# Optimization experiments

Hardware: AMD Instinct MI355X
Metric: run time of the kernel (lower is better)

## Reference

```python
"""Hybrid streaming-encoder trunk: DEPTH interleaved residual layers.

Layer i uses token mixer (i mod 3) alone, then a channel mixer:
  0: multi-scale causal pooling mixer (PoolFormer style, windows 2/4/8/16)
  1: stick-breaking attention with per-head QK RMS-norm (no positional encoding)
  2: S5 complex-diagonal state-space layer (ZOH, associative scan) + GELU/GLU
Every layer: x += mixer(rmsnorm(x)); x += conv_ffn(rmsnorm(x)), where conv_ffn is a
gated MLP with a causal depthwise width-3 convolution over positions between the
up-projection and the SiLU gate.
All mixers are causal per frame (strictly stronger than chunk-causal with CHUNK=64).

Input  x: (BATCH, SEQ, D_MODEL) float32
Output  : (BATCH, SEQ, D_MODEL)
"""
import math
import jax, jax.numpy as jnp
from jax import lax

D_MODEL = 2048
BATCH = 4
SEQ = 2048
DEPTH = 4

N_MIXERS = 3
N_POOL_LAYERS = (DEPTH + 2) // 3
N_SB_LAYERS = (DEPTH + 1) // 3
N_SSM_LAYERS = DEPTH // 3

POOL_WINDOWS = (2, 4, 8, 16)
N_POOL_GROUPS = len(POOL_WINDOWS)
POOL_GROUP_DIM = D_MODEL // N_POOL_GROUPS

SB_HEAD_DIM = 128
SB_HEADS = D_MODEL // SB_HEAD_DIM
Q_BLOCK = 128

SSM_GROUP_CH = 16
SSM_GROUPS = D_MODEL // SSM_GROUP_CH
SSM_STATE = 64
SSM_DT_MIN = 1e-3
SSM_DT_MAX = 1e-1

D_FF = 5632
CONV_WIDTH = 3

RMS_EPS = 1e-6


def rms_norm(x, g):
    xf = x.astype(jnp.float32)
    y = xf * lax.rsqrt(jnp.mean(xf * xf, axis=-1, keepdims=True) + RMS_EPS)
    return (y * g.astype(jnp.float32)).astype(x.dtype)


def multiscale_pool_mixer(h, w, b, scale):
    bsz, seq, _ = h.shape
    hf = h.astype(jnp.float32).reshape(bsz, seq, N_POOL_GROUPS, POOL_GROUP_DIM)
    cs = jnp.cumsum(hf, axis=1)
    cs = jnp.concatenate([jnp.zeros_like(cs[:, :1]), cs], axis=1)
    t = jnp.arange(seq)[:, None]
    win = jnp.array(POOL_WINDOWS, dtype=jnp.int32)[None, :]
    lo = jnp.maximum(t + 1 - win, 0)
    cnt = (t + 1 - lo).astype(jnp.float32)
    grp = jnp.arange(N_POOL_GROUPS)[None, :]
    lower = cs[:, lo, grp]
    mean = (cs[:, 1:] - lower) / cnt[None, :, :, None]
    pooled = mean - hf
    y = jnp.einsum('bsgc,gcd->bsgd', pooled, w.astype(jnp.float32))
    y = y.reshape(bsz, seq, D_MODEL) + b.astype(jnp.float32)
    return (y * scale.astype(jnp.float32)).astype(h.dtype)


def stick_breaking_attention(h, w_qkv, q_gain, k_gain, w_o):
    bsz, seq, _ = h.shape
    qkv = (h @ w_qkv).reshape(bsz, seq, 3, SB_HEADS, SB_HEAD_DIM)
    q = rms_norm(qkv[:, :, 0], q_gain).astype(jnp.float32).transpose(0, 2, 1, 3)
    k = rms_norm(qkv[:, :, 1], k_gain).astype(jnp.float32).transpose(0, 2, 1, 3)
    v = qkv[:, :, 2].transpose(0, 2, 1, 3)
    inv_sqrt_d = 1.0 / math.sqrt(SB_HEAD_DIM)
    outs = []
    for blk in range(seq // Q_BLOCK):
        q0 = blk * Q_BLOCK
        kv_len = q0 + Q_BLOCK
        qb = q[:, :, q0:kv_len]
        kb = k[:, :, :kv_len]
        vb = v[:, :, :kv_len]
        z = jnp.einsum('bhqd,bhkd->bhqk', qb, kb) * inv_sqrt_d
        t_idx = q0 + jnp.arange(Q_BLOCK)[:, None]
        s_idx = jnp.arange(kv_len)[None, :]
        mask = s_idx < t_idx
        log_beta = jax.nn.log_sigmoid(z)
        log_1m_beta = jnp.where(mask, jax.nn.log_sigmoid(-z), 0.0)
        log_remain = lax.cumsum(log_1m_beta, axis=3, reverse=True) - log_1m_beta
        attn = jnp.where(mask, jnp.exp(log_beta + log_remain), 0.0)
        outs.append(jnp.einsum('bhqk,bhkd->bhqd', attn.astype(vb.dtype), vb))
    o = jnp.concatenate(outs, axis=2)
    o = o.transpose(0, 2, 1, 3).reshape(bsz, seq, D_MODEL)
    return o @ w_o


def _ssm_combine(e1, e2):
    a1r, a1i, b1r, b1i = e1
    a2r, a2i, b2r, b2i = e2
    return (a2r * a1r - a2i * a1i,
            a2r * a1i + a2i * a1r,
            a2r * b1r - a2i * b1i + b2r,
            a2r * b1i + a2i * b1r + b2i)


def s5_mixer(h, lam_re, lam_im, log_step, b_re, b_im, c_re, c_im, d_skip, w_glu, b_glu):
    bsz, seq, _ = h.shape
    u = h.astype(jnp.float32).reshape(bsz, seq, SSM_GROUPS, SSM_GROUP_CH)
    lr = lam_re.astype(jnp.float32)
    li = lam_im.astype(jnp.float32)
    step = jnp.exp(log_step.astype(jnp.float32))[:, None]
    mag = jnp.exp(lr * step)
    lb_re = mag * jnp.cos(li * step)
    lb_im = mag * jnp.sin(li * step)
    den = lr * lr + li * li
    f_re = ((lb_re - 1.0) * lr + lb_im * li) / den
    f_im = (lb_im * lr - (lb_re - 1.0) * li) / den
    br = b_re.astype(jnp.float32)
    bi = b_im.astype(jnp.float32)
    bb_re = f_re[..., None] * br - f_im[..., None] * bi
    bb_im = f_re[..., None] * bi + f_im[..., None] * br
    bu_re = jnp.einsum('bsgh,gph->bsgp', u, bb_re)
    bu_im = jnp.einsum('bsgh,gph->bsgp', u, bb_im)
    a_re = jnp.broadcast_to(lb_re, bu_re.shape)
    a_im = jnp.broadcast_to(lb_im, bu_im.shape)
    _, _, xs_re, xs_im = lax.associative_scan(_ssm_combine, (a_re, a_im, bu_re, bu_im), axis=1)
    y = (jnp.einsum('bsgp,ghp->bsgh', xs_re, c_re.astype(jnp.float32))
         - jnp.einsum('bsgp,ghp->bsgh', xs_im, c_im.astype(jnp.float32))
         + d_skip.astype(jnp.float32).reshape(SSM_GROUPS, SSM_GROUP_CH) * u)
    y = jax.nn.gelu(y.reshape(bsz, seq, D_MODEL)).astype(h.dtype)
    gv = y @ w_glu + b_glu
    val, gate = jnp.split(gv, 2, axis=-1)
    return val * jax.nn.sigmoid(gate)


def conv_ffn(h, w_up, conv_w, conv_b, w_down):
    seq = h.shape[1]
    up = h @ w_up
    padded = jnp.pad(up, ((0, 0), (CONV_WIDTH - 1, 0), (0, 0)))
    c = conv_b + sum(conv_w[j] * padded[:, j:j + seq] for j in range(CONV_WIDTH))
    val, gate = jnp.split(c, 2, axis=-1)
    return (jax.nn.silu(gate) * val) @ w_down


def setup_inputs(seed: int = 0) -> dict:
    key = jax.random.key(seed)
    ks = jax.random.split(key, 26)
    f32 = jnp.float32
    nrm = lambda k, shape, s: jax.random.normal(k, shape, f32) * s
    lam_im_base = jnp.pi * jnp.arange(SSM_STATE, dtype=f32)
    return {
        "x": jax.random.normal(ks[0], (BATCH, SEQ, D_MODEL), f32),
        "norm_mix_g": 1.0 + nrm(ks[1], (DEPTH, D_MODEL), 0.02),
        "norm_ffn_g": 1.0 + nrm(ks[2], (DEPTH, D_MODEL), 0.02),
        "pool_w": nrm(ks[3], (N_POOL_LAYERS, N_POOL_GROUPS, POOL_GROUP_DIM, POOL_GROUP_DIM), POOL_GROUP_DIM ** -0.5),
        "pool_b": nrm(ks[4], (N_POOL_LAYERS, D_MODEL), 0.01),
        "pool_scale": 1.0 + nrm(ks[5], (N_POOL_LAYERS, D_MODEL), 0.02),
        "sb_w_qkv": nrm(ks[6], (N_SB_LAYERS, D_MODEL, 3 * D_MODEL), D_MODEL ** -0.5),
        "sb_q_gain": 1.0 + nrm(ks[7], (N_SB_LAYERS, SB_HEAD_DIM), 0.02),
        "sb_k_gain": 1.0 + nrm(ks[8], (N_SB_LAYERS, SB_HEAD_DIM), 0.02),
        "sb_w_o": nrm(ks[9], (N_SB_LAYERS, D_MODEL, D_MODEL), D_MODEL ** -0.5),
        "ssm_lam_re": -0.5 + nrm(ks[10], (N_SSM_LAYERS, SSM_GROUPS, SSM_STATE), 0.01),
        "ssm_lam_im": lam_im_base + nrm(ks[11], (N_SSM_LAYERS, SSM_GROUPS, SSM_STATE), 0.01),
        "ssm_log_step": jax.random.uniform(ks[12], (N_SSM_LAYERS, SSM_GROUPS), f32,
                                           math.log(SSM_DT_MIN), math.log(SSM_DT_MAX)),
        "ssm_b_re": nrm(ks[13], (N_SSM_LAYERS, SSM_GROUPS, SSM_STATE, SSM_GROUP_CH), (2 * SSM_GROUP_CH) ** -0.5),
        "ssm_b_im": nrm(ks[14], (N_SSM_LAYERS, SSM_GROUPS, SSM_STATE, SSM_GROUP_CH), (2 * SSM_GROUP_CH) ** -0.5),
        "ssm_c_re": nrm(ks[15], (N_SSM_LAYERS, SSM_GROUPS, SSM_GROUP_CH, SSM_STATE), (2 * SSM_STATE) ** -0.5),
        "ssm_c_im": nrm(ks[16], (N_SSM_LAYERS, SSM_GROUPS, SSM_GROUP_CH, SSM_STATE), (2 * SSM_STATE) ** -0.5),
        "ssm_d": nrm(ks[17], (N_SSM_LAYERS, D_MODEL), 1.0),
        "ssm_w_glu": nrm(ks[18], (N_SSM_LAYERS, D_MODEL, 2 * D_MODEL), D_MODEL ** -0.5),
        "ssm_b_glu": nrm(ks[19], (N_SSM_LAYERS, 2 * D_MODEL), 0.01),
        "ffn_w_up": nrm(ks[20], (DEPTH, D_MODEL, 2 * D_FF), D_MODEL ** -0.5),
        "ffn_conv_w": nrm(ks[21], (DEPTH, CONV_WIDTH, 2 * D_FF), CONV_WIDTH ** -0.5),
        "ffn_conv_b": nrm(ks[22], (DEPTH, 2 * D_FF), 0.01),
        "ffn_w_down": nrm(ks[23], (DEPTH, D_FF, D_MODEL), D_FF ** -0.5),
    }


def reference(x, norm_mix_g, norm_ffn_g, pool_w, pool_b, pool_scale,
              sb_w_qkv, sb_q_gain, sb_k_gain, sb_w_o,
              ssm_lam_re, ssm_lam_im, ssm_log_step, ssm_b_re, ssm_b_im,
              ssm_c_re, ssm_c_im, ssm_d, ssm_w_glu, ssm_b_glu,
              ffn_w_up, ffn_conv_w, ffn_conv_b, ffn_w_down):
    for i in range(DEPTH):
        kind = i % N_MIXERS
        j = i // N_MIXERS
        h = rms_norm(x, norm_mix_g[i])
        if kind == 0:
            m = multiscale_pool_mixer(h, pool_w[j], pool_b[j], pool_scale[j])
        elif kind == 1:
            m = stick_breaking_attention(h, sb_w_qkv[j], sb_q_gain[j], sb_k_gain[j], sb_w_o[j])
        else:
            m = s5_mixer(h, ssm_lam_re[j], ssm_lam_im[j], ssm_log_step[j], ssm_b_re[j], ssm_b_im[j],
                         ssm_c_re[j], ssm_c_im[j], ssm_d[j], ssm_w_glu[j], ssm_b_glu[j])
        x = x + m
        x = x + conv_ffn(rms_norm(x, norm_ffn_g[i]), ffn_w_up[i], ffn_conv_w[i], ffn_conv_b[i], ffn_w_down[i])
    return x
```

## Files before the change

kernel.hip:

```cpp
#include <hip/hip_runtime.h>
#include <hip/hip_cooperative_groups.h>
#include <cstdio>
#include <cstdint>
namespace cg = cooperative_groups;

#ifndef MK_MULTI
#define MK_MULTI 0
#endif

#define LAS __attribute__((address_space(3)))
typedef unsigned short bf16_t;
typedef short bf16x8 __attribute__((ext_vector_type(8)));
typedef float f32x2 __attribute__((ext_vector_type(2)));
typedef float f32x4 __attribute__((ext_vector_type(4)));
typedef float f32x16 __attribute__((ext_vector_type(16)));
typedef unsigned u32x2 __attribute__((ext_vector_type(2)));
typedef unsigned u32x4 __attribute__((ext_vector_type(4)));
typedef __bf16 bf16x2_t __attribute__((ext_vector_type(2)));

constexpr int DM = 2048, NB = 4, SEQ = 2048, MTOK = NB * SEQ, DFF = 5632, DFF2 = 2 * DFF, DEPTH = 4;
constexpr int NHEAD = 16, HD = 128, SSM_G = 128, SSM_P = 64, SSM_H = 16;
constexpr float RMS_EPS = 1e-6f;
constexpr int NTHR = 512, NWAVE = 8;

// ... 308 lines not shown
    for (int i = 0; i < 16; ++i) { const int kk = 4 * i + kq_; f32x4 t = v[i];
        if (gain) t = t * gain[k0 + kk];
        LAS float* s = scr + kk * 65 + nn; s[0] = t[0]; s[1] = t[1]; s[2] = t[2]; s[3] = t[3]; }
    asm volatile("s_waitcnt lgkmcnt(0)" ::: "memory");
    const int c = lane & 7;
#pragma unroll
    for (int j = 0; j < 8; ++j) { const int n = (lane >> 3) + 8 * j; const LAS float* s = scr + (8 * c) * 65 + n;
        u32x4 o; o.x = pk2(s[0 * 65], s[1 * 65]); o.y = pk2(s[2 * 65], s[3 * 65]); o.z = pk2(s[4 * 65], s[5 * 65]); o.w = pk2(s[6 * 65], s[7 * 65]);
        *(u32x4*)(WT + (size_t)(drow0 + n) * K + k0 + 8 * c) = o; }
    asm volatile("s_waitcnt lgkmcnt(0)" ::: "memory");
}
__device__ __forceinline__ int pair_row(int n0, int H) { const int gsel = n0 >= H ? 1 : 0, nn = n0 - gsel * H; return (nn >> 7) * 256 + gsel * 128 + (nn & 127); }
__device__ __forceinline__ bool tr_matrix(int& it, const float* W, int K, int N, bf16_t* WT, int drow_base, int pairH, const float* gain, LAS float* scr, int lane) {
    const int nb = N / 64, cnt = (K / 64) * nb;
    if (it >= cnt) { it -= cnt; return false; }
    const int kb = it / nb, n0 = (it % nb) * 64;
    tr_item(W, K, N, WT, kb * 64, n0, drow_base + (pairH ? pair_row(n0, pairH) : n0), gain, scr, lane);
    return true;
}

__device__ __forceinline__ void norm_row(const float* __restrict__ xrow, const float* __restrict__ g, bf16_t* __restrict__ orow, int lane) {
    f32x4 v[8]; float s = 0.f;
#pragma unroll
    for (int j = 0; j < 8; ++j) { v[j] = ((const f32x4*)xrow)[lane + 64 * j]; s += (v[j][0] * v[j][0] + v[j][1] * v[j][1]) + (v[j][2] * v[j][2] + v[j][3] * v[j][3]); }
    const float rstd = 1.0f / sqrtf(wave_sum(s) * (1.0f / DM) + RMS_EPS);
#pragma unroll
    for (int j = 0; j < 8; ++j) { const f32x4 gv = ((const f32x4*)g)[lane + 64 * j]; const f32x4 o = v[j] * rstd * gv;
        u32x2 w; w.x = pk2(o[0], o[1]); w.y = pk2(o[2], o[3]); ((u32x2*)orow)[lane + 64 * j] = w; }
}
__device__ __forceinline__ void norm_phase(const float* x, const float* g, bf16_t* hn, int gw, int ngw, int lane) {
    for (int m = gw; m < MTOK; m += ngw) norm_row(x + (size_t)m * DM, g, hn + (size_t)m * DM, lane);
}

__device__ __forceinline__ f32x4 ldx4(const float* x, const bf16_t* x16, size_t idx) {
    if (x16) { const u32x2 w = *(const u32x2*)(x16 + idx); return (f32x4){bflo(w.x), bfhi(w.x), bflo(w.y), bfhi(w.y)}; }
    return *(const f32x4*)(x + idx);
}
__device__ __forceinline__ void pool_phase(const float* __restrict__ x, const bf16_t* __restrict__ x16, const float* __restrict__ g, const float* rsq, bf16_t* __restrict__ pooled, LAS unsigned char* lds, int tid, int wid, int lane, int bid) {
    LAS float* rs = (LAS float*)lds;
    for (int chunk = bid; chunk < MTOK / 32; chunk += gridDim.x) {
        const int t0 = chunk * 32, bstart = (t0 / SEQ) * SEQ;
        for (int i = wid; i < 47; i += NWAVE) { const int r = t0 - 15 + i; float val = 0.f;
            if (r >= bstart && rsq) val = rstd_of(wave_sum(lane < 32 ? rsq[(size_t)r * 64 + lane] : 0.f));
            else if (r >= bstart) { float s = 0.f; const f32x4* xr = (const f32x4*)(x + (size_t)r * DM);
#pragma unroll
                for (int j = 0; j < 8; ++j) { const f32x4 v = xr[lane + 64 * j]; s += (v[0] * v[0] + v[1] * v[1]) + (v[2] * v[2] + v[3] * v[3]); }
                val = 1.0f / sqrtf(wave_sum(s) * (1.0f / DM) + RMS_EPS); }
            if (lane == 0) rs[i] = val; }
        __syncthreads();
        const int c = tid * 4, w = 2 << (c >> 9);
        const f32x4 gv = *(const f32x4*)(g + c);
        f32x4 S = {0.f, 0.f, 0.f, 0.f};
        for (int j = 1; j < w; ++j) { const int r = t0 - j; if (r >= bstart) S += ldx4(x, x16, (size_t)r * DM + c) * rs[15 - j]; }
        for (int tt = 0; tt < 32; ++tt) { const int r = t0 + tt;
            const f32x4 h = ldx4(x, x16, (size_t)r * DM + c) * rs[15 + tt];
            S += h;
            const int tin = r - bstart; const float inv = 1.0f / (float)(tin + 1 < w ? tin + 1 : w);
            const f32x4 p = (S * inv - h) * gv;
            u32x2 o; o.x = pk2(p[0], p[1]); o.y = pk2(p[2], p[3]); *(u32x2*)(pooled + (size_t)r * DM + c) = o;
            const int ro = r - w + 1; if (ro >= bstart) S -= ldx4(x, x16, (size_t)ro * DM + c) * rs[ro - (t0 - 15)]; }
        __syncthreads();
    }
}

__device__ __forceinline__ void convfix_phase(const float* __restrict__ halo, const float* __restrict__ cw, const float* __restrict__ cb, bf16_t* __restrict__ act, int gtid, int ngt) {
    constexpr int NQ = DFF / 4, NCHUNK = MTOK / 128;
    for (int item = gtid; item < NCHUNK * 2 * NQ; item += ngt) {
        const int c = item / (2 * NQ), r = (item / NQ) & 1, f = (item % NQ) * 4, vcol = (f >> 7) * 256 + (f & 127);
        const bool first = ((c * 128) % SEQ) == 0;
        const float* hc = halo + (size_t)(c * 4) * DFF2 + vcol; const float* hp = hc - (size_t)4 * DFF2;
        const f32x4 z = {0.f, 0.f, 0.f, 0.f};
        const f32x4 v0 = *(const f32x4*)(hc + (size_t)r * DFF2), g0 = *(const f32x4*)(hc + (size_t)r * DFF2 + 128);
        f32x4 v1, g1, v2, g2;
        if (r == 1) { v1 = *(const f32x4*)(hc); g1 = *(const f32x4*)(hc + 128); if (first) { v2 = z; g2 = z; } else { v2 = *(const f32x4*)(hp + (size_t)3 * DFF2); g2 = *(const f32x4*)(hp + (size_t)3 * DFF2 + 128); } }
        else if (first) { v1 = z; g1 = z; v2 = z; g2 = z; }
        else { v1 = *(const f32x4*)(hp + (size_t)3 * DFF2); g1 = *(const f32x4*)(hp + (size_t)3 * DFF2 + 128); v2 = *(const f32x4*)(hp + (size_t)2 * DFF2); g2 = *(const f32x4*)(hp + (size_t)2 * DFF2 + 128); }
        const f32x4 cv = *(const f32x4*)(cb + f) + *(const f32x4*)(cw + f) * v2 + *(const f32x4*)(cw + DFF2 + f) * v1 + *(const f32x4*)(cw + 2 * DFF2 + f) * v0;
        const f32x4 cg = *(const f32x4*)(cb + DFF + f) + *(const f32x4*)(cw + DFF + f) * g2 + *(const f32x4*)(cw + DFF2 + DFF + f) * g1 + *(const f32x4*)(cw + 2 * DFF2 + DFF + f) * g0;
        u32x2 w; w.x = pk2(cg[0] * fast_sigmoid(cg[0]) * cv[0], cg[1] * fast_sigmoid(cg[1]) * cv[1]); w.y = pk2(cg[2] * fast_sigmoid(cg[2]) * cv[2], cg[3] * fast_sigmoid(cg[3]) * cv[3]);
        *(u32x2*)(act + (size_t)(c * 128 + r) * DFF + f) = w;
    }
}

__device__ __forceinline__ void convfix_tile(const float* __restrict__ halo, const float* __restrict__ cw, const float* __restrict__ cb, bf16_t* __restrict__ act, int pm, int tid) {
    constexpr int NQ = DFF / 4;
    const int cA = 2 * pm; const bool first = ((cA * 128) % SEQ) == 0;
    for (int q = tid; q < NQ; q += NTHR) {
        const int f = q * 4, vcol = (f >> 7) * 256 + (f & 127);
        const float* hA = halo + (size_t)(cA * 4) * DFF2 + vcol; const float* hP = first ? hA : hA - (size_t)4 * DFF2; const float* hB = hA + (size_t)4 * DFF2;
        f32x4 c[2][4];
#pragma unroll
        for (int part = 0; part < 2; ++part) {
            const int po = part * DFF, ho = part * 128;
            const f32x4 w0 = *(const f32x4*)(cw + po + f), w1 = *(const f32x4*)(cw + DFF2 + po + f), w2 = *(const f32x4*)(cw + 2 * DFF2 + po + f), bb = *(const f32x4*)(cb + po + f);
            f32x4 u[8];
#pragma unroll
            for (int k = 0; k < 2; ++k) {
                u[k] = *(const f32x4*)(hP + (size_t)(2 + k) * DFF2 + ho); u[2 + k] = *(const f32x4*)(hA + (size_t)k * DFF2 + ho);
                u[4 + k] = *(const f32x4*)(hA + (size_t)(2 + k) * DFF2 + ho); u[6 + k] = *(const f32x4*)(hB + (size_t)k * DFF2 + ho); }
            if (first) { const f32x4 z = {0.f, 0.f, 0.f, 0.f}; u[0] = z; u[1] = z; }
#pragma unroll
            for (int o = 0; o < 4; ++o) { const int i = (o < 2) ? 2 + o : 4 + o; c[part][o] = bb + w0 * u[i - 2] + w1 * u[i - 1] + w2 * u[i]; }
        }
#pragma unroll
        for (int o = 0; o < 4; ++o) { const f32x4 cv = c[0][o], cg = c[1][o];
            u32x2 w; w.x = pk2(cg[0] * fast_sigmoid(cg[0]) * cv[0], cg[1] * fast_sigmoid(cg[1]) * cv[1]); w.y = pk2(cg[2] * fast_sigmoid(cg[2]) * cv[2], cg[3] * fast_sigmoid(cg[3]) * cv[3]);
            *(u32x2*)(act + (size_t)((cA + (o >> 1)) * 128 + (o & 1)) * DFF + f) = w; }
    }
}

__device__ __forceinline__ void qknorm_phase(bf16_t* __restrict__ qk, const float* __restrict__ qg, const float* __restrict__ kg, int gw, int ngw, int lane) {
    const float QS = 1.4426950408889634f * 0.08838834764831845f;
    for (int it = gw; it < MTOK * 2; it += ngw) {
        const int row = it >> 1, part = it & 1;
        bf16_t* p = qk + (size_t)row * 4096 + part * 2048;
        const float* gg = part ? kg : qg; const float sc = part ? 1.0f : QS;
#pragma unroll
        for (int j = 0; j < 4; ++j) {
            const int c = lane + 64 * j;
            const u32x4 w = *(const u32x4*)(p + c * 8);
            float v[8];
#pragma unroll
            for (int q = 0; q < 4; ++q) { v[2 * q] = bflo(w[q]); v[2 * q + 1] = bfhi(w[q]); }
            float s = 0.f;
#pragma unroll
            for (int e = 0; e < 8; ++e) s += v[e] * v[e];
            s += __shfl_xor(s, 1); s += __shfl_xor(s, 2); s += __shfl_xor(s, 4); s += __shfl_xor(s, 8);
            const float rstd = sc / sqrtf(s * (1.0f / HD) + RMS_EPS);
            const int d0 = (c & 15) * 8;
            const f32x4 ga = *(const f32x4*)(gg + d0), gb = *(const f32x4*)(gg + d0 + 4);
            u32x4 o; o.x = pk2(v[0] * rstd * ga[0], v[1] * rstd * ga[1]); o.y = pk2(v[2] * rstd * ga[2], v[3] * rstd * ga[3]);
            o.z = pk2(v[4] * rstd * gb[0], v[5] * rstd * gb[1]); o.w = pk2(v[6] * rstd * gb[2], v[7] * rstd * gb[3]);
            *(u32x4*)(p + c * 8) = o;
        }
    }
}

constexpr int AK_ROWB = 272, AV_ROWB = 144, AK_BUF = 64 * AK_ROWB, AV_BUF = 128 * AV_ROWB;
constexpr float ATT_DONE_LOG2 = 60.0f;
__device__ __forceinline__ u32x4 knorm8(u32x4 w, const f32x4 ga, const f32x4 gb) {
    float v[8];
#pragma unroll
    for (int q = 0; q < 4; ++q) { v[2 * q] = bflo(w[q]); v[2 * q + 1] = bfhi(w[q]); }
    float ss = 0.f;
#pragma unroll
    for (int e = 0; e < 8; ++e) ss += v[e] * v[e];
    ss += __shfl_xor(ss, 1); ss += __shfl_xor(ss, 2); ss += __shfl_xor(ss, 4); ss += __shfl_xor(ss, 8);
    const float r = __builtin_amdgcn_rsqf(ss * (1.0f / HD) + RMS_EPS);
    u32x4 o; o.x = pk2(v[0] * r * ga[0], v[1] * r * ga[1]); o.y = pk2(v[2] * r * ga[2], v[3] * r * ga[3]); o.z = pk2(v[4] * r * gb[0], v[5] * r * gb[1]); o.w = pk2(v[6] * r * gb[2], v[7] * r * gb[3]);
    return o;
}
__device__ __forceinline__ void attn_unit(int b, int h, int qb, const bf16_t* __restrict__ QK, const bf16_t* __restrict__ VT, bf16_t* __restrict__ O, const float* __restrict__ qg, const float* __restrict__ kg,
                                          LAS unsigned char* lds, int tid, int wid, int lane) {
    const int r32 = lane & 31, hi = lane >> 5;
    const int q0 = qb * 256, NT = (q0 + 256) / 64;
    LAS unsigned char* Kb = lds; LAS unsigned char* Vb = lds + 2 * AK_BUF;
    LAS unsigned* flags = (LAS unsigned*)(lds + 2 * AK_BUF + 2 * AV_BUF);
    const int kc0 = tid, kc1 = tid + 512;
    const bf16_t* kg0 = QK + (size_t)(b * SEQ + (kc0 >> 4)) * 4096 + 2048 + h * HD + (kc0 & 15) * 8;
    const bf16_t* kg1 = QK + (size_t)(b * SEQ + (kc1 >> 4)) * 4096 + 2048 + h * HD + (kc1 & 15) * 8;
    const bf16_t* vg0 = VT + (size_t)(h * HD + (kc0 >> 3)) * MTOK + b * SEQ + (kc0 & 7) * 8;
    const bf16_t* vg1 = VT + (size_t)(h * HD + (kc1 >> 3)) * MTOK + b * SEQ + (kc1 & 7) * 8;
    const int kl0 = (kc0 >> 4) * AK_ROWB + (kc0 & 15) * 16, kl1 = (kc1 >> 4) * AK_ROWB + (kc1 & 15) * 16;
    const int vl0 = (kc0 >> 3) * AV_ROWB + (kc0 & 7) * 16, vl1 = (kc1 >> 3) * AV_ROWB + (kc1 & 7) * 16;
    const f32x4 kga = *(const f32x4*)(kg + (tid & 15) * 8), kgb = *(const f32x4*)(kg + (tid & 15) * 8 + 4);
    const int tq = q0 + wid * 32 + r32;
    bf16x8 qr[8];
    { const bf16_t* qp = QK + (size_t)(b * SEQ + tq) * 4096 + h * HD + hi * 8;
      u32x4 raw[8]; float ss = 0.f;
#pragma unroll
      for (int ks = 0; ks < 8; ++ks) { raw[ks] = *(const u32x4*)(qp + ks * 16);
#pragma unroll
          for (int q = 0; q < 4; ++q) { const float a = bflo(raw[ks][q]), c = bfhi(raw[ks][q]); ss += a * a + c * c; } }
      ss += __shfl_xor(ss, 32);
      const float r = __builtin_amdgcn_rsqf(ss * (1.0f / HD) + RMS_EPS) * (1.4426950408889634f * 0.08838834764831845f);
#pragma unroll
      for (int ks = 0; ks < 8; ++ks) { const f32x4 ga = *(const f32x4*)(qg + ks * 16 + hi * 8), gb = *(const f32x4*)(qg + ks * 16 + hi * 8 + 4); u32x4 o;
          o.x = pk2(bflo(raw[ks][0]) * r * ga[0], bfhi(raw[ks][0]) * r * ga[1]); o.y = pk2(bflo(raw[ks][1]) * r * ga[2], bfhi(raw[ks][1]) * r * ga[3]);
          o.z = pk2(bflo(raw[ks][2]) * r * gb[0], bfhi(raw[ks][2]) * r * gb[1]); o.w = pk2(bflo(raw[ks][3]) * r * gb[2], bfhi(raw[ks][3]) * r * gb[3]);
          qr[ks] = __builtin_bit_cast(bf16x8, o); } }
    const int krow = 16 * ((r32 >> 2) & 1) + (r32 & 3) + 4 * (r32 >> 3);
    const int kfo = krow * AK_ROWB + hi * 16, vfo = r32 * AV_ROWB + hi * 32;
    f32x16 o[4];
#pragma unroll
    for (int d = 0; d < 4; ++d)
#pragma unroll
        for (int r = 0; r < 16; ++r) o[d][r] = 0.f;
    float R = 0.f; bool wdone = false;
    u32x4 sk0, sk1, sv0, sv1;
    { const int kt = NT - 1; sk0 = *(const u32x4*)(kg0 + (size_t)kt * 64 * 4096); sk1 = *(const u32x4*)(kg1 + (size_t)kt * 64 * 4096); sv0 = *(const u32x4*)(vg0 + kt * 64); sv1 = *(const u32x4*)(vg1 + kt * 64); }
    *(LAS u32x4*)(Kb + kl0) = knorm8(sk0, kga, kgb); *(LAS u32x4*)(Kb + kl1) = knorm8(sk1, kga, kgb); *(LAS u32x4*)(Vb + vl0) = sv0; *(LAS u32x4*)(Vb + vl1) = sv1;
    __syncthreads();
    int buf = 0;
// ... 195 lines not shown
#pragma unroll
                        for (int ks = 0; ks < 4; ++ks) { const bf16x8 xa = *(const LAS bf16x8*)(xs + (tb + l16) * S5_XS_ROWB + (ks * 32 + kq * 8) * 2); y = __builtin_amdgcn_mfma_f32_16x16x32_bf16(xa, cm[ks], y, 0, 0, 0); }
#pragma unroll
                        for (int i = 0; i < 4; ++i) { const int tk = tb + 4 * kq + i; const float v = y[i] + dsk * (bf2f(us[k2][i]) * RT[cc * 64 + tk] * gS);
                            const float a2 = 1.5957691216057308f * (v + 0.044715f * v * v * v);
                            Y[(size_t)(b * SEQ + cc * 64 + tk) * DM + g * SSM_H + l16] = (bf16_t)(pk2(v * fast_sigmoid(a2), 0.f) & 0xffffu); } }
                }
                S5_BAR();
            }
        }
        __syncthreads();
    }
}

#define XB_TMO      128
#define XB_XCNT(j)  (256  + 64 * (j))
#define XB_XSUB(j)  (1280 + 64 * (j))
#define XB_XGEN(j)  (2304 + 64 * (j))
#define XB_TOP      3328
#define XB_TOPGEN   3392
#define XCD_BAR_WORDS 3456
#define XB_SPIN_CAP (1u << 22)
constexpr int CTL_QUEUE_WORD = 4096;
constexpr size_t CTL_ZERO_BYTES = (CTL_QUEUE_WORD + 64 * 4) * sizeof(unsigned);
__device__ __forceinline__ unsigned xb_ld(unsigned* p)              { return __hip_atomic_load(p, __ATOMIC_RELAXED, __HIP_MEMORY_SCOPE_AGENT); }
__device__ __forceinline__ unsigned xb_add(unsigned* p, unsigned v) { return __hip_atomic_fetch_add(p, v, __ATOMIC_RELAXED, __HIP_MEMORY_SCOPE_AGENT); }
__device__ __forceinline__ unsigned xb_xcc_id() { return (unsigned)__builtin_amdgcn_s_getreg((3 << 11) | 20) & 0xFu; }
#define XB_SPIN(cond, bar) do { unsigned _sp = 0; while (cond) { __builtin_amdgcn_s_sleep(1); \
    if ((++_sp & 255u) == 0u) { if (xb_ld(&(bar)[XB_TMO])) break; if (_sp > XB_SPIN_CAP) { atomicAdd(&(bar)[XB_TMO], 1u); break; } } } } while (0)
struct XcdBarrier { unsigned* bar; unsigned x; volatile LAS unsigned* st; };
__device__ __forceinline__ XcdBarrier xcd_barrier_post(unsigned* bar, volatile LAS unsigned* st) {
    XcdBarrier b; b.bar = bar; b.x = xb_xcc_id(); b.st = st;
    if (threadIdx.x == 0) (void)xb_add(&bar[XB_XCNT(b.x)], 1u);
    return b;
}
__device__ __forceinline__ void xcd_barrier_complete(unsigned* bar, unsigned x, unsigned& nloc, unsigned& nx) {
    const unsigned G = gridDim.x * gridDim.y * gridDim.z;
    unsigned sum, cnt, mine, sp = 0u;
    for (;;) {
        sum = 0u; cnt = 0u; mine = 0u;
#pragma unroll
        for (unsigned j = 0; j < 16; ++j) { const unsigned c = xb_ld(&bar[XB_XCNT(j)]); sum += c; cnt += (c > 0u) ? 1u : 0u; mine = (j == x) ? c : mine; }
        if (sum == G) break;
        __builtin_amdgcn_s_sleep(1);
        if ((++sp & 255u) == 0u) { if (xb_ld(&bar[XB_TMO])) break; if (sp > XB_SPIN_CAP) { atomicAdd(&bar[XB_TMO], 1u); break; } }
    }
    nloc = mine > 0u ? mine : 1u; nx = cnt > 0u ? cnt : 1u;
}
__device__ __forceinline__ void xcd_barrier(const XcdBarrier& b) {
    asm volatile("s_waitcnt vmcnt(0)" ::: "memory");
    __syncthreads();
    if (threadIdx.x == 0) {
        unsigned* bar = b.bar;
        __builtin_amdgcn_s_waitcnt(0);
        unsigned nloc = b.st[0], nx = b.st[1];
        if (nloc == 0u) { xcd_barrier_complete(bar, b.x, nloc, nx); b.st[0] = nloc; b.st[1] = nx; }
        const unsigned old = xb_add(&bar[XB_XSUB(b.x)], 1u);
        const unsigned gen = old / nloc;
        if (old + 1u == (gen + 1u) * nloc) {
            __builtin_amdgcn_fence(__ATOMIC_RELEASE, "agent");
            asm volatile("s_waitcnt vmcnt(0)" ::: "memory");
            const unsigned og = xb_add(&bar[XB_TOP], 1u);
            const unsigned tg = og / nx;
            if (og + 1u == (tg + 1u) * nx) xb_add(&bar[XB_TOPGEN], 1u);
            else XB_SPIN(xb_ld(&bar[XB_TOPGEN]) == tg, bar);
            __builtin_amdgcn_fence(__ATOMIC_ACQUIRE, "agent");
            xb_add(&bar[XB_XGEN(b.x)], 1u);
            asm volatile("s_waitcnt vmcnt(0)" ::: "memory");
        } else {
            XB_SPIN(xb_ld(&bar[XB_XGEN(b.x)]) == gen, bar);
            __builtin_amdgcn_fence(__ATOMIC_ACQUIRE, "agent");
            asm volatile("s_waitcnt vmcnt(0)" ::: "memory");
        }
    }
    __syncthreads();
}

struct Args { const float* in[24]; float* out; unsigned char* ws; int ph_lo, ph_hi; };
enum { I_X = 0, I_NMG, I_NFG, I_POOLW, I_POOLB, I_POOLS, I_QKVW, I_QG, I_KG, I_OW, I_LRE, I_LIM, I_LSTEP, I_BRE, I_BIM, I_CRE, I_CIM, I_SD, I_GLUW, I_GLUB, I_UPW, I_CONVW, I_CONVB, I_DNW };

__device__ __forceinline__ const Args* kargs();
__device__ __forceinline__ const float* IN(int i);
__device__ __forceinline__ bf16_t* WSP(size_t off);
__device__ __forceinline__ int up_dn_items() { return 32 * 176 + 88 * 32; }
__device__ __forceinline__ void convert_up_dn(int it, int l, LAS float* scr, int lane) {
    if (tr_matrix(it, IN(I_UPW) + (size_t)l * DM * DFF2, DM, DFF2, WSP(WS_UPW) + (size_t)l * DFF2 * DM, 0, DFF, IN(I_NFG) + (size_t)l * DM, scr, lane)) return;
    (void)tr_matrix(it, IN(I_DNW) + (size_t)l * DFF * DM, DFF, DM, WSP(WS_DNW) + (size_t)l * DM * DFF, 0, 0, nullptr, scr, lane);
}
__device__ __forceinline__ void convert_layer(int l, unsigned* ctr, LAS unsigned char* lds, int tid, int wid, int lane) {
    const int kind = l % 3;
    const int nmix = (kind == 1) ? (32 * 96 + 32 * 32) : (kind == 2) ? (32 * 64) : 0;
    const int total = nmix + up_dn_items();
    LAS float* scr = (LAS float*)(lds + wid * (64 * 65 * 4));
    volatile LAS unsigned* slot = (volatile LAS unsigned*)(lds + LDS_BYTES - 8);
    for (;;) {
        if (tid == 0) *slot = __hip_atomic_fetch_add(ctr, 16u, __ATOMIC_RELAXED, __HIP_MEMORY_SCOPE_AGENT);
        __syncthreads();
        const int base = (int)*slot;
        __syncthreads();
        if (base >= total) break;
#pragma unroll 1
        for (int k = 0; k < 2; ++k) { int it = base + k * NWAVE + wid; if (it >= total) continue;
            if (kind == 1) { if (tr_matrix(it, IN(I_QKVW), DM, 3 * DM, WSP(WS_QKVW), 0, 0, IN(I_NMG) + (size_t)l * DM, scr, lane)) continue;
                             if (tr_matrix(it, IN(I_OW), DM, DM, WSP(WS_OW), 0, 0, nullptr, scr, lane)) continue; }
            if (kind == 2) { if (tr_matrix(it, IN(I_GLUW), DM, 2 * DM, WSP(WS_GLUW), 0, DM, nullptr, scr, lane)) continue; }
            convert_up_dn(it, l, scr, lane); }
    }
}
__device__ __forceinline__ const Args* kargs() { return (const Args*)__builtin_amdgcn_kernarg_segment_ptr(); }
__device__ __forceinline__ const float* IN(int i) { int z = 0; asm volatile("" : "+s"(z)); return kargs()->in[i + z]; }
__device__ __forceinline__ float* OUTP() { int z = 0; asm volatile("" : "+s"(z)); return (&kargs()->out)[z]; }
__device__ __forceinline__ float* RSQP(int k) { int z = 0; asm volatile("" : "+s"(z)); return (float*)((&kargs()->ws)[z] + WS_RSQ) + (size_t)k * MTOK * 64; }
__device__ __forceinline__ bf16_t* WSP(size_t off) { int z = 0; asm volatile("" : "+s"(z)); return (bf16_t*)((&kargs()->ws)[z] + off); }

__global__ void __launch_bounds__(NTHR, 2) mega_fwd(Args a) {
    extern __shared__ __attribute__((aligned(16))) unsigned char lds_raw[];
    LAS unsigned char* lds = (LAS unsigned char*)lds_raw;
    cg::grid_group grid = cg::this_grid();
#define G_ ((int)gridDim.x)
#define GW_ (bid * NWAVE + wid)
#define NGW_ (G_ * NWAVE)
    const int lo = a.ph_lo, hi = a.ph_hi;
    int ph = 0;
    volatile LAS unsigned* xst = (volatile LAS unsigned*)(lds + LDS_BYTES - 16);
    if (threadIdx.x < 2) xst[threadIdx.x] = 0u;
    if (a.ph_lo < 0) grid.sync();
    (void)xcd_barrier_post((unsigned*)(a.ws + WS_CTL), xst);
#define PH_BEGIN if (ph >= lo && ph < hi) { int tid = threadIdx.x; asm volatile("" : "+v"(tid)); int bid = blockIdx.x; asm volatile("" : "+s"(bid)); const int lane = tid & 63, wid = __builtin_amdgcn_readfirstlane(tid >> 6); (void)lane; (void)wid; (void)bid;
#define PH_END   if (ph + 1 < hi) { XcdBarrier xb_; xb_.bar = (unsigned*)WSP(WS_CTL); xb_.x = xb_xcc_id(); xb_.st = xst; xcd_barrier(xb_); } } ++ph;

    PH_BEGIN
        LAS float* scr = (LAS float*)(lds + wid * (64 * 65 * 4));
        constexpr int I_POOL = 8 * 8;
        const int NIT = 8 * I_POOL + up_dn_items();
        for (int it0 = GW_; it0 < NIT; it0 += NGW_) {
            int it = it0; bool done = false;
            for (int m = 0; m < 8 && !done; ++m) done = tr_matrix(it, IN(I_POOLW) + (size_t)m * 512 * 512, 512, 512, WSP(WS_POOLW) + (size_t)(m >> 2) * 2048 * 512, (m & 3) * 512, 0, nullptr, scr, lane);
            if (!done) convert_up_dn(it, 0, scr, lane);
        }
        __syncthreads();
        pool_phase(IN(I_X), nullptr, IN(I_NMG), nullptr, WSP(WS_MIX), lds, tid, wid, lane, bid);
    PH_END

    for (int li = 0; li < DEPTH; ++li) {
        const int kind = li % 3, lj = li / 3;
        if (kind == 0) {
            if (li != 0) { PH_BEGIN pool_phase(nullptr, WSP(WS_HN), IN(I_NMG) + (size_t)li * DM, RSQP(2 * li - 1), WSP(WS_MIX), lds, tid, wid, lane, bid); PH_END }
            PH_BEGIN
                pg8::Gemm g{WSP(WS_MIX), WSP(WS_POOLW) + (size_t)lj * 2048 * 512}; pg8::StaticOrder S; S.init(MTOK, DM, G_, bid);
                if (li == 0) { pg8::EpiResid<0> E{IN(I_X), nullptr, IN(I_POOLB) + (size_t)lj * DM, IN(I_POOLS) + (size_t)lj * DM, WSP(WS_HN), RSQP(2 * li)}; pg8::gemm_phase<512, DM, 512, 2, false>(lds, g, S, E, tid); }
                else { pg8::EpiResid<1> E{nullptr, nullptr, IN(I_POOLB) + (size_t)lj * DM, IN(I_POOLS) + (size_t)lj * DM, WSP(WS_HN), RSQP(2 * li)}; pg8::gemm_phase<512, DM, 512, 2, false>(lds, g, S, E, tid); }
            PH_END
        } else if (kind == 1) {
            PH_BEGIN
                { pg8::Gemm g{WSP(WS_HN), WSP(WS_QKVW)}; pg8::StaticOrder S; S.init(MTOK, 2 * DM, G_, bid); pg8::EpiBf16<1> E{WSP(WS_QK), 2 * DM, RSQP(2 * li - 1), 8, lds}; pg8::gemm_phase<DM, DM, DM, 0, false>(lds, g, S, E, tid); }
                { pg8::Gemm g{WSP(WS_QKVW) + (size_t)2 * DM * DM, WSP(WS_HN)}; pg8::StaticOrder S; S.init(DM, MTOK, G_, bid); pg8::EpiBf16<2> E{WSP(WS_VT), MTOK, RSQP(2 * li - 1), 8, lds}; pg8::gemm_phase<DM, DM, DM, 0, false>(lds, g, S, E, tid); }
            PH_END
            PH_BEGIN attn_phase(WSP(WS_QK), WSP(WS_VT), WSP(WS_MIX), IN(I_QG), IN(I_KG), lds, tid, wid, lane, bid); PH_END
            PH_BEGIN
                pg8::Gemm g{WSP(WS_MIX), WSP(WS_OW)}; pg8::StaticOrder S; S.init(MTOK, DM, G_, bid);
                pg8::EpiResid<1> E{nullptr, nullptr, nullptr, nullptr, WSP(WS_HN), RSQP(2 * li)}; pg8::gemm_phase<DM, DM, DM, 0, false>(lds, g, S, E, tid);
            PH_END
        } else {
            PH_BEGIN s5_phase(WSP(WS_HN), WSP(WS_MIX), RSQP(2 * li - 1), IN(I_NMG) + (size_t)li * DM, IN(I_LRE), IN(I_LIM), IN(I_LSTEP), IN(I_BRE), IN(I_BIM), IN(I_CRE), IN(I_CIM), IN(I_SD), lds, tid, wid, lane, bid); PH_END
            PH_BEGIN
                pg8::Gemm g{WSP(WS_MIX), WSP(WS_GLUW)}; pg8::StaticOrder S; S.init(MTOK, 2 * DM, G_, bid);
                pg8::EpiGlu E{IN(I_GLUB), WSP(WS_HN), RSQP(2 * li)}; pg8::gemm_phase<DM, DM, DM, 0, false>(lds, g, S, E, tid);
            PH_END
        }
        PH_BEGIN
            pg8::Gemm g{WSP(WS_HN), WSP(WS_UPW) + (size_t)li * DFF2 * DM}; pg8::StaticOrder S; S.init(MTOK, DFF2, G_, bid);
            pg8::EpiConv E{(unsigned char*)WSP(0), IN(I_CONVW) + (size_t)li * 3 * DFF2, IN(I_CONVB) + (size_t)li * DFF2, 2 * li, (kind == 2) ? 16 : 8, lds}; pg8::gemm_phase<DM, DM, DM, 0, true>(lds, g, S, E, tid);
            if (li + 1 < DEPTH)
                convert_layer(li + 1, (unsigned*)WSP(WS_CTL) + CTL_QUEUE_WORD + 64 * li, lds, tid, wid, lane);
        PH_END
        PH_BEGIN
            pg8::Gemm g{WSP(WS_ACT), WSP(WS_DNW) + (size_t)li * DM * DFF}; pg8::StaticOrder S; S.init(MTOK, DM, G_, bid);
            { pg8::Unit fu; int lastpm = -1; for (int i = 0; S.next(i, fu); ++i) if (fu.pm != lastpm) { lastpm = fu.pm; convfix_tile((const float*)WSP(WS_UP), IN(I_CONVW) + (size_t)li * 3 * DFF2, IN(I_CONVB) + (size_t)li * DFF2, WSP(WS_ACT), fu.pm, tid); }
              asm volatile("s_waitcnt vmcnt(0)" ::: "memory"); __syncthreads(); }
            if (li < DEPTH - 1) { pg8::EpiResid<1> E{nullptr, nullptr, nullptr, nullptr, WSP(WS_HN), RSQP(2 * li + 1)}; pg8::gemm_phase<DFF, DFF, DFF, 0, false>(lds, g, S, E, tid); }
            else { pg8::EpiResid<2> E{nullptr, OUTP(), nullptr, nullptr, WSP(WS_HN), nullptr}; pg8::gemm_phase<DFF, DFF, DFF, 0, false>(lds, g, S, E, tid); }
        PH_END
    }
#undef PH_BEGIN
#undef PH_END
}
constexpr int N_PHASES = 17;

extern "C" void kernel_launch(void* const* d_in, const int* in_sizes, int n_in, void* d_out, int out_size, void* d_ws, size_t ws_size, hipStream_t stream) {
    static int grid = 0;
    if (grid == 0) {
        if (n_in != 24 || out_size != MTOK * DM || ws_size < WS_END) { fprintf(stderr, "kernel_launch: unexpected shapes (n_in %d out %d ws %zu)\n", n_in, out_size, ws_size); grid = -1; return; }
        int dev = 0, cus = 0, per_cu = 0;
        hipGetDevice(&dev); hipDeviceGetAttribute(&cus, hipDeviceAttributeMultiprocessorCount, dev);
        if (hipFuncSetAttribute((const void*)mega_fwd, hipFuncAttributeMaxDynamicSharedMemorySize, LDS_BYTES) != hipSuccess) { fprintf(stderr, "kernel_launch: hipFuncSetAttribute failed\n"); grid = -1; return; }
        if (hipOccupancyMaxActiveBlocksPerMultiprocessor(&per_cu, (const void*)mega_fwd, NTHR, LDS_BYTES) != hipSuccess || per_cu < 1) { fprintf(stderr, "kernel_launch: occupancy query says %d\n", per_cu); per_cu = 1; }
        (void)hipGetLastError();
        grid = cus * per_cu;
        if (grid > 256) grid = 256;
    }
    if (grid < 0) return;
    Args a{};
    for (int i = 0; i < 24; ++i) a.in[i] = (const float*)d_in[i];
    a.out = (float*)d_out; a.ws = (unsigned char*)d_ws;
    if (hipMemsetAsync((char*)d_ws + WS_CTL, 0, CTL_ZERO_BYTES, stream) != hipSuccess) { fprintf(stderr, "kernel_launch: hipMemsetAsync failed\n"); return; }
#if MK_MULTI
    for (int p = 0; p < N_PHASES; ++p) { a.ph_lo = p; a.ph_hi = p + 1; hipLaunchKernelGGL(mega_fwd, dim3(grid), dim3(NTHR), LDS_BYTES, stream, a); }
#else
    a.ph_lo = 0; a.ph_hi = N_PHASES;
    void* args[] = {&a};
    hipError_t e = hipLaunchCooperativeKernel((const void*)mega_fwd, dim3(grid), dim3(NTHR), args, LDS_BYTES, stream);
    if (e != hipSuccess) fprintf(stderr, "kernel_launch: cooperative launch failed: %s (grid %d)\n", hipGetErrorString(e), grid);
#endif
}
```

Baseline: 2.677 ms.

## Move down-proj weight conversion into per-layer queue and restore separate convfix phase

Weight transposition for the down-projection is deferred from the first phase and layer-ahead conversion into the same layer's post-up-GEMM work queue, so only the up weights for the next layer are converted ahead. The per-tile conv fixup, previously done inline before each down GEMM tile, becomes a separate grid-wide convfix phase with its own barrier, adding four phases. This rebalances work across phases and removes redundant per-tile fixup at the cost of extra grid barriers and a dependency on the down-weight conversion finishing before the down GEMM.

Measured after the change: 2.629 ms (median of 2 runs). Within noise of the previous version (-1.8%).

```diff
diff --git a/kernel.hip b/kernel.hip
--- a/kernel.hip
+++ b/kernel.hip
@@ -414,33 +414,6 @@
     }
 }
 
-__device__ __forceinline__ void convfix_tile(const float* __restrict__ halo, const float* __restrict__ cw, const float* __restrict__ cb, bf16_t* __restrict__ act, int pm, int tid) {
-    constexpr int NQ = DFF / 4;
-    const int cA = 2 * pm; const bool first = ((cA * 128) % SEQ) == 0;
-    for (int q = tid; q < NQ; q += NTHR) {
-        const int f = q * 4, vcol = (f >> 7) * 256 + (f & 127);
-        const float* hA = halo + (size_t)(cA * 4) * DFF2 + vcol; const float* hP = first ? hA : hA - (size_t)4 * DFF2; const float* hB = hA + (size_t)4 * DFF2;
-        f32x4 c[2][4];
-#pragma unroll
-        for (int part = 0; part < 2; ++part) {
-            const int po = part * DFF, ho = part * 128;
-            const f32x4 w0 = *(const f32x4*)(cw + po + f), w1 = *(const f32x4*)(cw + DFF2 + po + f), w2 = *(const f32x4*)(cw + 2 * DFF2 + po + f), bb = *(const f32x4*)(cb + po + f);
-            f32x4 u[8];
-#pragma unroll
-            for (int k = 0; k < 2; ++k) {
-                u[k] = *(const f32x4*)(hP + (size_t)(2 + k) * DFF2 + ho); u[2 + k] = *(const f32x4*)(hA + (size_t)k * DFF2 + ho);
-                u[4 + k] = *(const f32x4*)(hA + (size_t)(2 + k) * DFF2 + ho); u[6 + k] = *(const f32x4*)(hB + (size_t)k * DFF2 + ho); }
-            if (first) { const f32x4 z = {0.f, 0.f, 0.f, 0.f}; u[0] = z; u[1] = z; }
-#pragma unroll
-            for (int o = 0; o < 4; ++o) { const int i = (o < 2) ? 2 + o : 4 + o; c[part][o] = bb + w0 * u[i - 2] + w1 * u[i - 1] + w2 * u[i]; }
-        }
-#pragma unroll
-        for (int o = 0; o < 4; ++o) { const f32x4 cv = c[0][o], cg = c[1][o];
-            u32x2 w; w.x = pk2(cg[0] * fast_sigmoid(cg[0]) * cv[0], cg[1] * fast_sigmoid(cg[1]) * cv[1]); w.y = pk2(cg[2] * fast_sigmoid(cg[2]) * cv[2], cg[3] * fast_sigmoid(cg[3]) * cv[3]);
-            *(u32x2*)(act + (size_t)((cA + (o >> 1)) * 128 + (o & 1)) * DFF + f) = w; }
-    }
-}
-
 __device__ __forceinline__ void qknorm_phase(bf16_t* __restrict__ qk, const float* __restrict__ qg, const float* __restrict__ kg, int gw, int ngw, int lane) {
     const float QS = 1.4426950408889634f * 0.08838834764831845f;
     for (int it = gw; it < MTOK * 2; it += ngw) {
@@ -802,15 +775,17 @@
 __device__ __forceinline__ const Args* kargs();
 __device__ __forceinline__ const float* IN(int i);
 __device__ __forceinline__ bf16_t* WSP(size_t off);
-__device__ __forceinline__ int up_dn_items() { return 32 * 176 + 88 * 32; }
-__device__ __forceinline__ void convert_up_dn(int it, int l, LAS float* scr, int lane) {
-    if (tr_matrix(it, IN(I_UPW) + (size_t)l * DM * DFF2, DM, DFF2, WSP(WS_UPW) + (size_t)l * DFF2 * DM, 0, DFF, IN(I_NFG) + (size_t)l * DM, scr, lane)) return;
-    (void)tr_matrix(it, IN(I_DNW) + (size_t)l * DFF * DM, DFF, DM, WSP(WS_DNW) + (size_t)l * DM * DFF, 0, 0, nullptr, scr, lane);
-}
-__device__ __forceinline__ void convert_layer(int l, unsigned* ctr, LAS unsigned char* lds, int tid, int wid, int lane) {
-    const int kind = l % 3;
+constexpr int UP_ITEMS = 32 * 176, DN_ITEMS = 88 * 32;
+__device__ __forceinline__ bool convert_up(int& it, int l, LAS float* scr, int lane) {
+    return tr_matrix(it, IN(I_UPW) + (size_t)l * DM * DFF2, DM, DFF2, WSP(WS_UPW) + (size_t)l * DFF2 * DM, 0, DFF, IN(I_NFG) + (size_t)l * DM, scr, lane);
+}
+__device__ __forceinline__ bool convert_dn(int& it, int l, LAS float* scr, int lane) {
+    return tr_matrix(it, IN(I_DNW) + (size_t)l * DFF * DM, DFF, DM, WSP(WS_DNW) + (size_t)l * DM * DFF, 0, 0, nullptr, scr, lane);
+}
+__device__ __forceinline__ void convert_layer(int lc, unsigned* ctr, LAS unsigned char* lds, int tid, int wid, int lane) {
+    const int l = lc + 1, kind = (l < DEPTH) ? l % 3 : 0;
     const int nmix = (kind == 1) ? (32 * 96 + 32 * 32) : (kind == 2) ? (32 * 64) : 0;
-    const int total = nmix + up_dn_items();
+    const int total = DN_ITEMS + ((l < DEPTH) ? nmix + UP_ITEMS : 0);
     LAS float* scr = (LAS float*)(lds + wid * (64 * 65 * 4));
     volatile LAS unsigned* slot = (volatile LAS unsigned*)(lds + LDS_BYTES - 8);
     for (;;) {
@@ -821,10 +796,11 @@
         if (base >= total) break;
 #pragma unroll 1
         for (int k = 0; k < 2; ++k) { int it = base + k * NWAVE + wid; if (it >= total) continue;
+            if (convert_dn(it, lc, scr, lane)) continue;
             if (kind == 1) { if (tr_matrix(it, IN(I_QKVW), DM, 3 * DM, WSP(WS_QKVW), 0, 0, IN(I_NMG) + (size_t)l * DM, scr, lane)) continue;
                              if (tr_matrix(it, IN(I_OW), DM, DM, WSP(WS_OW), 0, 0, nullptr, scr, lane)) continue; }
             if (kind == 2) { if (tr_matrix(it, IN(I_GLUW), DM, 2 * DM, WSP(WS_GLUW), 0, DM, nullptr, scr, lane)) continue; }
-            convert_up_dn(it, l, scr, lane); }
+            (void)convert_up(it, l, scr, lane); }
     }
 }
 __device__ __forceinline__ const Args* kargs() { return (const Args*)__builtin_amdgcn_kernarg_segment_ptr(); }
@@ -852,11 +828,11 @@
     PH_BEGIN
         LAS float* scr = (LAS float*)(lds + wid * (64 * 65 * 4));
         constexpr int I_POOL = 8 * 8;
-        const int NIT = 8 * I_POOL + up_dn_items();
+        const int NIT = 8 * I_POOL + UP_ITEMS;
         for (int it0 = GW_; it0 < NIT; it0 += NGW_) {
             int it = it0; bool done = false;
             for (int m = 0; m < 8 && !done; ++m) done = tr_matrix(it, IN(I_POOLW) + (size_t)m * 512 * 512, 512, 512, WSP(WS_POOLW) + (size_t)(m >> 2) * 2048 * 512, (m & 3) * 512, 0, nullptr, scr, lane);
-            if (!done) convert_up_dn(it, 0, scr, lane);
+            if (!done) (void)convert_up(it, 0, scr, lane);
         }
         __syncthreads();
         pool_phase(IN(I_X), nullptr, IN(I_NMG), nullptr, WSP(WS_MIX), lds, tid, wid, lane, bid);
@@ -891,13 +867,11 @@
         PH_BEGIN
             pg8::Gemm g{WSP(WS_HN), WSP(WS_UPW) + (size_t)li * DFF2 * DM}; pg8::StaticOrder S; S.init(MTOK, DFF2, G_, bid);
             pg8::EpiConv E{(unsigned char*)WSP(0), IN(I_CONVW) + (size_t)li * 3 * DFF2, IN(I_CONVB) + (size_t)li * DFF2, 2 * li, (kind == 2) ? 16 : 8, lds}; pg8::gemm_phase<DM, DM, DM, 0, true>(lds, g, S, E, tid);
-            if (li + 1 < DEPTH)
-                convert_layer(li + 1, (unsigned*)WSP(WS_CTL) + CTL_QUEUE_WORD + 64 * li, lds, tid, wid, lane);
+            convert_layer(li, (unsigned*)WSP(WS_CTL) + CTL_QUEUE_WORD + 64 * li, lds, tid, wid, lane);
         PH_END
+        PH_BEGIN convfix_phase((const float*)WSP(WS_UP), IN(I_CONVW) + (size_t)li * 3 * DFF2, IN(I_CONVB) + (size_t)li * DFF2, WSP(WS_ACT), bid * NTHR + tid, G_ * NTHR); PH_END
         PH_BEGIN
             pg8::Gemm g{WSP(WS_ACT), WSP(WS_DNW) + (size_t)li * DM * DFF}; pg8::StaticOrder S; S.init(MTOK, DM, G_, bid);
-            { pg8::Unit fu; int lastpm = -1; for (int i = 0; S.next(i, fu); ++i) if (fu.pm != lastpm) { lastpm = fu.pm; convfix_tile((const float*)WSP(WS_UP), IN(I_CONVW) + (size_t)li * 3 * DFF2, IN(I_CONVB) + (size_t)li * DFF2, WSP(WS_ACT), fu.pm, tid); }
-              asm volatile("s_waitcnt vmcnt(0)" ::: "memory"); __syncthreads(); }
             if (li < DEPTH - 1) { pg8::EpiResid<1> E{nullptr, nullptr, nullptr, nullptr, WSP(WS_HN), RSQP(2 * li + 1)}; pg8::gemm_phase<DFF, DFF, DFF, 0, false>(lds, g, S, E, tid); }
             else { pg8::EpiResid<2> E{nullptr, OUTP(), nullptr, nullptr, WSP(WS_HN), nullptr}; pg8::gemm_phase<DFF, DFF, DFF, 0, false>(lds, g, S, E, tid); }
         PH_END
@@ -905,7 +879,7 @@
 #undef PH_BEGIN
 #undef PH_END
 }
-constexpr int N_PHASES = 17;
+constexpr int N_PHASES = 21;
 
 extern "C" void kernel_launch(void* const* d_in, const int* in_sizes, int n_in, void* d_out, int out_size, void* d_ws, size_t ws_size, hipStream_t stream) {
     static int grid = 0;
```
